# Optimization experiments

Hardware: AMD Instinct MI355X
Metric: run time of the kernel (lower is better)

## Reference

```python
import functools
import jax, jax.numpy as jnp
from jax import lax

D_MODEL = 1024
BATCH = 8
SEQ = 2048
DEPTH = 1
DEC_BATCH = 128
DEC_SEQ = 4
PAST_LEN = 8192
PAGE_SIZE = 128

RET_HEADS = 4
RET_DK = 128
RET_DV = 256
RET_CHUNK = 128
MLA_HEADS = 8
MLA_Q_LORA = 384
MLA_KV_LORA = 256
MLA_D_NOPE = 128
MLA_D_ROPE = 64
MLA_D_V = 128
MLA_Q_BLOCK = 128
N_MEM = 256
X_HEADS = 4
X_HD = 64
N_BRANCH = 3
D_FF = -(-8 * D_MODEL // (3 * 256)) * 256
ROPE_BASE = 10000.0
RMS_EPS = 1e-6
IN_SIZES = (RET_HEADS * RET_DK, RET_HEADS * RET_DK, RET_HEADS * RET_DV, RET_HEADS * RET_DV,
            MLA_Q_LORA, MLA_KV_LORA, MLA_D_ROPE, X_HEADS * X_HD, N_BRANCH * D_MODEL)
D_IN = (2 * RET_HEADS * RET_DK + 2 * RET_HEADS * RET_DV + MLA_Q_LORA + MLA_KV_LORA
        + MLA_D_ROPE + X_HEADS * X_HD + N_BRANCH * D_MODEL)


def rms_norm(x, g):
    xf = x.astype(jnp.float32)
    y = xf * lax.rsqrt(jnp.mean(xf * xf, axis=-1, keepdims=True) + RMS_EPS)
    return (y * g.astype(jnp.float32)).astype(x.dtype)


def rope(x, pos):
    half = x.shape[-1] // 2
    inv = ROPE_BASE ** (-jnp.arange(half, dtype=jnp.float32) / half)
    ang = pos.astype(jnp.float32)[:, None] * inv[None, :]
    cos, sin = jnp.cos(ang)[:, None, :], jnp.sin(ang)[:, None, :]
    xf = x.astype(jnp.float32)
    x1, x2 = xf[..., :half], xf[..., half:]
    return jnp.concatenate([x1 * cos - x2 * sin, x1 * sin + x2 * cos], axis=-1).astype(x.dtype)


def split_cols(z):
    out, off = [], 0
    for n in IN_SIZES:
        out.append(z[..., off:off + n])
        off += n
    return out


def ret_log_gamma():
    return jnp.log1p(-jnp.exp2(-5.0 - jnp.arange(RET_HEADS, dtype=jnp.float32)))


def retention_chunk(q, k, v, s):
    L = q.shape[2]
    lg = ret_log_gamma()
    i = jnp.arange(L, dtype=jnp.float32)
    diff = i[:, None] - i[None, :]
    decay = jnp.where(diff[None] >= 0, jnp.exp(jnp.maximum(diff, 0.0)[None] * lg[:, None, None]), 0.0)
    q_dec = jnp.exp((i[None, :] + 1.0) * lg[:, None])
    k_dec = jnp.exp((L - 1.0 - i[None, :]) * lg[:, None])
    inner = jnp.einsum('bhid,bhjd->bhij', q, k) * decay
    o = (jnp.einsum('bhij,bhje->bhie', inner, v)
         + jnp.einsum('bhid,bhde->bhie', q * q_dec[None, :, :, None], s))
    s_new = (s * jnp.exp(L * lg)[None, :, None, None]
             + jnp.einsum('bhjd,bhje->bhde', k * k_dec[None, :, :, None], v))
    return o, s_new


def retention_prompt(q, k, v):
    b, S = q.shape[:2]
    nc = S // RET_CHUNK

    def to_chunks(t):
        return t.reshape(b, nc, RET_CHUNK, RET_HEADS, t.shape[-1]).transpose(1, 0, 3, 2, 4)

    def step(s, xs):
        qc, kc, vc = xs
        o, s = retention_chunk(qc, kc, vc, s)
        return s, o

    s0 = jnp.zeros((b, RET_HEADS, RET_DK, RET_DV), jnp.float32)
    s_fin, o = lax.scan(step, s0, (to_chunks(q), to_chunks(k), to_chunks(v)))
    o = o.transpose(1, 0, 3, 2, 4).reshape(b, S, RET_HEADS, RET_DV)
    return o, s_fin


def retention_sample(q, k, v, s0):
    tr = lambda t: t.transpose(0, 2, 1, 3)
    o, s = retention_chunk(tr(q), tr(k), tr(v), s0)
    return tr(o), s


def mla_prompt_attend(q_lat, q_pe, ckv, kpe):
    b, S = q_lat.shape[:2]
    nb = S // MLA_Q_BLOCK
    scale = (MLA_D_NOPE + MLA_D_ROPE) ** -0.5
    kpos = jnp.arange(S)

    def blk(xs):
        ql, qp, start = xs
        s = jnp.einsum('bqhl,bkl->bhqk', ql, ckv) + jnp.einsum('bqhr,bkr->bhqk', qp, kpe)
        qpos = start + jnp.arange(MLA_Q_BLOCK)
        mask = kpos[None, :] <= qpos[:, None]
        s = jnp.where(mask, s.astype(jnp.float32) * scale, -jnp.inf)
        p = jax.nn.softmax(s, axis=-1).astype(ckv.dtype)
        return jnp.einsum('bhqk,bkl->bqhl', p, ckv)

    def to_blocks(t):
        return t.reshape(b, nb, MLA_Q_BLOCK, *t.shape[2:]).swapaxes(0, 1)

    o = lax.map(blk, (to_blocks(q_lat), to_blocks(q_pe), jnp.arange(nb) * MLA_Q_BLOCK))
    return o.swapaxes(0, 1).reshape(b, S, MLA_HEADS, MLA_KV_LORA)


def mla_sample_attend(q_lat, q_pe, ckv_new, kpe_new, ckv_past, kpe_past):
    T = q_lat.shape[1]
    P = ckv_past.shape[1]
    scale = (MLA_D_NOPE + MLA_D_ROPE) ** -0.5
    s_past = (jnp.einsum('bqhl,bkl->bhqk', q_lat, ckv_past)
              + jnp.einsum('bqhr,bkr->bhqk', q_pe, kpe_past)).astype(jnp.float32) * scale
    s_new = (jnp.einsum('bqhl,bkl->bhqk', q_lat, ckv_new)
             + jnp.einsum('bqhr,bkr->bhqk', q_pe, kpe_new)).astype(jnp.float32) * scale
    causal = jnp.arange(T)[None, :] <= jnp.arange(T)[:, None]
    s_new = jnp.where(causal, s_new, -jnp.inf)
    p = jax.nn.softmax(jnp.concatenate([s_past, s_new], axis=-1), axis=-1)
    p_past = p[..., :P].astype(ckv_past.dtype)
    p_new = p[..., P:].astype(ckv_new.dtype)
    return (jnp.einsum('bhqk,bkl->bqhl', p_past, ckv_past)
            + jnp.einsum('bhqk,bkl->bqhl', p_new, ckv_new))


def mem_kv(mem, p):
    b, m, _ = mem.shape
    mn = rms_norm(mem, p['norm_mem'])
    k = (mn @ p['w_mem_k']).reshape(b, m, X_HEADS, X_HD)
    v = (mn @ p['w_mem_v']).reshape(b, m, X_HEADS, X_HD)
    return k, v


def mem_attend(q, mk, mv):
    s = jnp.einsum('bshd,bmhd->bhsm', q, mk).astype(jnp.float32) * (X_HD ** -0.5)
    p = jax.nn.softmax(s, axis=-1).astype(mv.dtype)
    return jnp.einsum('bhsm,bmhd->bshd', p, mv)


def decoder_layer(x, pos, mem_k, mem_v, p, ret_fn, mla_fn):
    b, s, _ = x.shape
    u = rms_norm(x, p['norm_mix_pre'])
    rq, rk, rv, rg, cq, ckv, kpe, xq, gates = split_cols(u @ p['w_in'])

    rq = rope(rq.reshape(b, s, RET_HEADS, RET_DK), pos).astype(jnp.float32)
    rk = rope(rk.reshape(b, s, RET_HEADS, RET_DK), pos).astype(jnp.float32) * (RET_DK ** -0.5)
    rv = rv.reshape(b, s, RET_HEADS, RET_DV).astype(jnp.float32)
    o_ret, ret_state = ret_fn(rq, rk, rv)
    o_ret = o_ret * lax.rsqrt(jnp.mean(o_ret * o_ret, axis=-1, keepdims=True) + RMS_EPS)
    o_ret = (jax.nn.silu(rg.astype(jnp.float32)) * o_ret.reshape(b, s, RET_HEADS * RET_DV)).astype(x.dtype)
    a_ret = o_ret @ p['w_ret_o']

    cq = rms_norm(cq, p['norm_q_lat'])
    q = (cq @ p['w_uq']).reshape(b, s, MLA_HEADS, MLA_D_NOPE + MLA_D_ROPE)
    q_nope, q_pe = q[..., :MLA_D_NOPE], rope(q[..., MLA_D_NOPE:], pos)
    q_lat = jnp.einsum('bshd,hld->bshl', q_nope, p['w_uk'])
    ckv = rms_norm(ckv, p['norm_kv_lat'])
    kpe = rope(kpe[:, :, None, :], pos)[:, :, 0, :]
    o_lat = mla_fn(q_lat, q_pe, ckv, kpe)
    o_mla = jnp.einsum('bshl,hld->bshd', o_lat, p['w_uv']).reshape(b, s, MLA_HEADS * MLA_D_V)
    a_mla = o_mla @ p['w_mla_o']

    o_x = mem_attend(xq.reshape(b, s, X_HEADS, X_HD), mem_k, mem_v).reshape(b, s, X_HEADS * X_HD)
    a_x = o_x @ p['w_x_o']

    g = jax.nn.sigmoid(gates.astype(jnp.float32)).reshape(b, s, N_BRANCH, D_MODEL)
    mixed = (g[:, :, 0] * a_ret + g[:, :, 1] * a_mla + g[:, :, 2] * a_x).astype(x.dtype)
    h = x + rms_norm(mixed @ p['w_out'], p['norm_mix_post'])
    f = rms_norm(h, p['norm_ffn_pre'])
    f = (jax.nn.silu(f @ p['w_ffn_gate']) * (f @ p['w_ffn_up'])) @ p['w_ffn_down']
    y = h + rms_norm(f, p['norm_ffn_post'])
    return y, ret_state, ckv, kpe


def setup_inputs(seed: int = 0) -> dict:
    key = jax.random.key(seed)
    ks = jax.random.split(key, 32)
    n_pages = PAST_LEN // PAGE_SIZE
    n_used = DEC_BATCH * n_pages
    n_pool = n_used + max(1, n_used // 4)

    def nrm(i, shape, scale=1.0):
        return jax.random.normal(ks[i], shape, jnp.float32) * scale

    def gain(i, n):
        return 1.0 + nrm(i, (DEPTH, n), 0.05)

    page_table = jax.random.permutation(ks[5], n_pool)[:n_used].reshape(DEC_BATCH, n_pages).astype(jnp.int32)
    return {
        'x_prompt': nrm(0, (BATCH, SEQ, D_MODEL)),
        'x_sample': nrm(1, (DEC_BATCH, DEC_SEQ, D_MODEL)),
        'mem_prompt': nrm(2, (BATCH, N_MEM, D_MODEL)),
        'cache_ckv': nrm(3, (DEPTH, n_pool, PAGE_SIZE, MLA_KV_LORA)),
        'cache_kpe': nrm(4, (DEPTH, n_pool, PAGE_SIZE, MLA_D_ROPE)),
        'page_table': page_table,
        'state_ret': nrm(6, (DEPTH, DEC_BATCH, RET_HEADS, RET_DK, RET_DV), 0.5),
        'cache_mem_k': nrm(7, (DEPTH, DEC_BATCH, N_MEM, X_HEADS, X_HD)),
        'cache_mem_v': nrm(8, (DEPTH, DEC_BATCH, N_MEM, X_HEADS, X_HD)),
        'norm_mix_pre': gain(9, D_MODEL),
        'norm_mix_post': gain(10, D_MODEL),
        'norm_ffn_pre': gain(11, D_MODEL),
        'norm_ffn_post': gain(12, D_MODEL),
        'norm_mem': gain(13, D_MODEL),
        'norm_q_lat': gain(14, MLA_Q_LORA),
        'norm_kv_lat': gain(15, MLA_KV_LORA),
        'w_in': nrm(16, (DEPTH, D_MODEL, D_IN), D_MODEL ** -0.5),
        'w_uq': nrm(17, (DEPTH, MLA_Q_LORA, MLA_HEADS * (MLA_D_NOPE + MLA_D_ROPE)), MLA_Q_LORA ** -0.5),
        'w_uk': nrm(18, (DEPTH, MLA_HEADS, MLA_KV_LORA, MLA_D_NOPE), MLA_KV_LORA ** -0.5),
        'w_uv': nrm(19, (DEPTH, MLA_HEADS, MLA_KV_LORA, MLA_D_V), MLA_KV_LORA ** -0.5),
        'w_mem_k': nrm(20, (DEPTH, D_MODEL, X_HEADS * X_HD), D_MODEL ** -0.5),
        'w_mem_v': nrm(21, (DEPTH, D_MODEL, X_HEADS * X_HD), D_MODEL ** -0.5),
        'w_ret_o': nrm(22, (DEPTH, RET_HEADS * RET_DV, D_MODEL), (RET_HEADS * RET_DV) ** -0.5),
        'w_mla_o': nrm(23, (DEPTH, MLA_HEADS * MLA_D_V, D_MODEL), (MLA_HEADS * MLA_D_V) ** -0.5),
        'w_x_o': nrm(24, (DEPTH, X_HEADS * X_HD, D_MODEL), (X_HEADS * X_HD) ** -0.5),
        'w_out': nrm(25, (DEPTH, D_MODEL, D_MODEL), D_MODEL ** -0.5),
        'w_ffn_gate': nrm(26, (DEPTH, D_MODEL, D_FF), D_MODEL ** -0.5),
        'w_ffn_up': nrm(27, (DEPTH, D_MODEL, D_FF), D_MODEL ** -0.5),
        'w_ffn_down': nrm(28, (DEPTH, D_FF, D_MODEL), D_FF ** -0.5),
    }


def reference(x_prompt, x_sample, mem_prompt, cache_ckv, cache_kpe, page_table, state_ret,
              cache_mem_k, cache_mem_v, norm_mix_pre, norm_mix_post, norm_ffn_pre, norm_ffn_post,
              norm_mem, norm_q_lat, norm_kv_lat, w_in, w_uq, w_uk, w_uv, w_mem_k, w_mem_v,
              w_ret_o, w_mla_o, w_x_o, w_out, w_ffn_gate, w_ffn_up, w_ffn_down):
    db = x_sample.shape[0]
    past_len = page_table.shape[1] * cache_ckv.shape[2]
    pos_p = jnp.arange(x_prompt.shape[1])
    pos_s = past_len + jnp.arange(x_sample.shape[1])

    y_prompt, y_sample = x_prompt, x_sample
# ... rest of the reference not shown
```

## Files before the change

kernel.hip:

```cpp
#include <hip/hip_runtime.h>
#include <cstdio>
#include <cstdint>

#ifndef PROBE_DUP
#define PROBE_DUP -1
#endif
#ifndef PROBE_SUB
#define PROBE_SUB 0xff
#endif
#ifndef MK_ONE_LAUNCH
#define MK_ONE_LAUNCH 1
#endif

#define LAS __attribute__((address_space(3)))
#define GAS __attribute__((address_space(1)))
#define DI __device__ __forceinline__
typedef float f32x4 __attribute__((ext_vector_type(4)));
typedef __bf16 bf16x2_t __attribute__((ext_vector_type(2)));
typedef float f32x2_t __attribute__((ext_vector_type(2)));
DI unsigned cvtpk(float lo, float hi) { f32x2_t v = {lo, hi}; bf16x2_t b = __builtin_convertvector(v, bf16x2_t); return __builtin_bit_cast(unsigned, b); }

namespace {
constexpr int DM = 1024, NB = 8, SEQ = 2048, NP = NB * SEQ, DB = 128, DS = 4, NS = DB * DS, NT = NP + NS;
constexpr int PAST = 8192, PAGE = 128, NPAGES = PAST / PAGE;
// ... 638 lines not shown
#pragma unroll
                for (int i = 0; i < 16; ++i) st[kb][i] = 0.f;
#pragma unroll
                for (int g_ = 0; g_ < KS / 4; ++g_) { bf16x8 kf[4];
#pragma unroll
                    for (int j = 0; j < 4; ++j) kf[j] = *(const LAS bf16x8*)(kb_ + ((32 * kb + l31) * KP + 16 * (4 * g_ + j) + 8 * h) * 2);
#pragma unroll
                    for (int j = 0; j < 4; ++j) st[kb] = MFMA32(kf[j], qf[4 * g_ + j], st[kb]);
                    __builtin_amdgcn_sched_barrier(0); }
            }
            if (CAUSAL && 64 * t + 63 > qpos0 + 32 * w) {
#pragma unroll
                for (int kb = 0; kb < 2; ++kb)
#pragma unroll
                    for (int i = 0; i < 16; ++i) { const int key = 64 * t + 32 * kb + crow(i, h); st[kb][i] = key <= qmine ? st[kb][i] : -INFINITY; }
            }
            float mx = -INFINITY;
#pragma unroll
            for (int kb = 0; kb < 2; ++kb)
#pragma unroll
                for (int i = 0; i < 16; ++i) mx = fmaxf(mx, st[kb][i]);
            mx = fmaxf(mx, __shfl_xor(mx, 32));
            const float mn = fmaxf(m, mx);
            { const float alpha = __builtin_amdgcn_exp2f((m - mn) * c2);
                lsum *= alpha;
#pragma unroll
                for (int b = 0; b < NBLK; ++b)
#pragma unroll
                    for (int i = 0; i < 16; ++i) o[b][i] *= alpha;
                m = mn;
            }
            const float nmc = -mn * c2;
            float ps = 0.f;
#pragma unroll
            for (int kb = 0; kb < 2; ++kb)
#pragma unroll
                for (int i = 0; i < 16; ++i) { const float p = __builtin_amdgcn_exp2f(__builtin_fmaf(st[kb][i], c2, nmc)); st[kb][i] = p; ps += p; }
            lsum += ps;
            bf16x8 pf[4];
#pragma unroll
            for (int ks = 0; ks < 4; ++ks) { const int kb = ks >> 1, s2 = ks & 1; u32x4_t pk;
                pk.x = cvtpk(st[kb][8 * s2 + 0], st[kb][8 * s2 + 1]); pk.y = cvtpk(st[kb][8 * s2 + 2], st[kb][8 * s2 + 3]);
                pk.z = cvtpk(st[kb][8 * s2 + 4], st[kb][8 * s2 + 5]); pk.w = cvtpk(st[kb][8 * s2 + 6], st[kb][8 * s2 + 7]); pf[ks] = __builtin_bit_cast(bf16x8, pk); }
            __builtin_amdgcn_sched_barrier(0);
#pragma unroll
            for (int b = 0; b < NBLK; ++b) { bf16x8 vf[4];
#pragma unroll
                for (int ks = 0; ks < 4; ++ks) { const LAS unsigned char* a_ = vb_ + ((32 * b + l31) * VP + 16 * ks + 4 * h) * 2;
                    const s16x4 lo = *(const LAS s16x4*)a_, hi = *(const LAS s16x4*)(a_ + 16);
                    vf[ks] = __builtin_shufflevector(lo, hi, 0, 1, 2, 3, 4, 5, 6, 7); }
#pragma unroll
                for (int ks = 0; ks < 4; ++ks) o[b] = MFMA32(vf[ks], pf[ks], o[b]);
                __builtin_amdgcn_sched_barrier(0); }
        }
        if (t + 1 < ntiles) FL_STORE(buf ^ 1);
        __syncthreads();
    }
#undef FL_LOAD
#undef FL_STORE
    lsum += __shfl_xor(lsum, 32);
    const float inv = 1.f / lsum;
    bf16_t* orow = O + (size_t)(32 * w + l31) * ldo;
#pragma unroll
    for (int b = 0; b < NBLK; ++b)
#pragma unroll
        for (int g = 0; g < 4; ++g) { u32x2_t pk; pk.x = cvtpk(o[b][4 * g + 0] * inv, o[b][4 * g + 1] * inv); pk.y = cvtpk(o[b][4 * g + 2] * inv, o[b][4 * g + 3] * inv);
            *(u32x2_t*)(orow + 32 * b + 8 * g + 4 * h) = pk; }
}
struct SrcMlaP { const bf16_t* kn; const bf16_t* kpe; const bf16_t* vt; const bf16_t* qraw; const bf16_t* qpe; int b, hh; size_t row0;
    DI bf16x8 qfrag(int r, int s_, int h8) const { return s_ < 8 ? *(const bf16x8*)(qraw + (row0 + r) * 1536 + hh * DQH + 16 * s_ + 8 * h8) : *(const bf16x8*)(qpe + (row0 + r) * 512 + hh * DROPE + 16 * (s_ - 8) + 8 * h8); }
    DI u32x4_t kpiece(int key, int d8) const { const size_t row = (size_t)b * SEQ + key;
        return d8 < 16 ? *(const u32x4_t*)(kn + row * 1024 + hh * DNOPE + d8 * 8) : *(const u32x4_t*)(kpe + row * DROPE + (d8 - 16) * 8); }
    DI u32x4_t vpiece(int dv, int key0) const { return *(const u32x4_t*)(vt + (size_t)(hh * DVH + dv) * NP + (size_t)b * SEQ + key0); } };
struct SrcMemP { const bf16_t* mk; const bf16_t* mvt; const bf16_t* xq; int b, hh; size_t row0;
    DI bf16x8 qfrag(int r, int s_, int h8) const { return *(const bf16x8*)(xq + (row0 + r) * ZLD + hh * XHD + 16 * s_ + 8 * h8); }
    DI u32x4_t kpiece(int key, int d8) const { return *(const u32x4_t*)(mk + ((size_t)b * NMEM + key) * 256 + hh * XHD + d8 * 8); }
    DI u32x4_t vpiece(int dv, int key0) const { return *(const u32x4_t*)(mvt + (size_t)(hh * XHD + dv) * (NB * NMEM) + (size_t)b * NMEM + key0); } };


DI void ret_chunk_state(const bf16_t* __restrict__ RVT, const bf16_t* __restrict__ RKtT, float* __restrict__ UT, int b, int h, int c) {
    const int tid = threadIdx.x, lane = tid & 63, w = __builtin_amdgcn_readfirstlane(tid >> 6), l31 = lane & 31, hh = lane >> 5;
    const size_t tok0 = (size_t)b * SEQ + c * 128;
    f32x16 acc[4];
#pragma unroll
    for (int kb = 0; kb < 4; ++kb)
#pragma unroll
        for (int i = 0; i < 16; ++i) acc[kb][i] = 0.f;
    const bf16_t* ap = RVT + (size_t)(h * RDV + 32 * w + l31) * NT + tok0 + 8 * hh;
    const bf16_t* bp = RKtT + (size_t)(h * RDK + l31) * NP + tok0 + 8 * hh;
#pragma unroll
    for (int s_ = 0; s_ < 8; ++s_) { const bf16x8 a = *(const bf16x8*)(ap + 16 * s_);
#pragma unroll
        for (int kb = 0; kb < 4; ++kb) { const bf16x8 bfr = *(const bf16x8*)(bp + (size_t)(32 * kb) * NP + 16 * s_); acc[kb] = MFMA32(a, bfr, acc[kb]); } }
    float* u = UT + (size_t)(((b * RH + h) * 16) + c) * 32768;
#pragma unroll
    for (int kb = 0; kb < 4; ++kb)
#pragma unroll
        for (int i = 0; i < 16; ++i) u[(32 * w + crow(i, hh)) * RDK + 32 * kb + l31] = acc[kb][i];
}
DI void ret_chunk_out(const bf16_t* __restrict__ RQt, const bf16_t* __restrict__ RKt, const bf16_t* __restrict__ RVT, const bf16_t* __restrict__ SPT, float* __restrict__ ORET, int b, int h, int c) {
    const int tid = threadIdx.x, lane = tid & 63, w = __builtin_amdgcn_readfirstlane(tid >> 6), l31 = lane & 31, hh = lane >> 5;
    const int ib = w & 3, vh = w >> 2;
    const size_t tok0 = (size_t)b * SEQ + c * 128;
    bf16x8 qf[8];
    { const bf16_t* qp = RQt + (tok0 + 32 * ib + l31) * 512 + h * RDK + 8 * hh;
#pragma unroll
      for (int s_ = 0; s_ < 8; ++s_) qf[s_] = *(const bf16x8*)(qp + 16 * s_); }
    f32x16 o[4];
#pragma unroll
    for (int blk = 0; blk < 4; ++blk)
#pragma unroll
        for (int i = 0; i < 16; ++i) o[blk][i] = 0.f;
    const bf16_t* vbase = RVT + (size_t)(h * RDV + 32 * (4 * vh) + l31) * NT + tok0 + 4 * hh;
#pragma unroll 1
    for (int jb = 0; jb <= ib; ++jb) {
        f32x16 x;
#pragma unroll
        for (int i = 0; i < 16; ++i) x[i] = 0.f;
        const bf16_t* kp = RKt + (tok0 + 32 * jb + l31) * 512 + h * RDK + 8 * hh;
#pragma unroll
        for (int s_ = 0; s_ < 8; ++s_) { const bf16x8 kf = *(const bf16x8*)(kp + 16 * s_); x = MFMA32(kf, qf[s_], x); }
        if (jb == ib) {
#pragma unroll
            for (int i = 0; i < 16; ++i) x[i] = (crow(i, hh) <= l31) ? x[i] : 0.f;
        }
#pragma unroll
        for (int s2 = 0; s2 < 2; ++s2) {
            u32x4_t pk; pk.x = cvtpk(x[8 * s2 + 0], x[8 * s2 + 1]); pk.y = cvtpk(x[8 * s2 + 2], x[8 * s2 + 3]); pk.z = cvtpk(x[8 * s2 + 4], x[8 * s2 + 5]); pk.w = cvtpk(x[8 * s2 + 6], x[8 * s2 + 7]);
            const bf16x8 pa = __builtin_bit_cast(bf16x8, pk);
#pragma unroll
            for (int blk = 0; blk < 4; ++blk) { const bf16_t* vp = vbase + (size_t)(32 * blk) * NT + 32 * jb + 16 * s2;
                const s16x4 lo = *(const s16x4*)vp, hi = *(const s16x4*)(vp + 8);
                const bf16x8 vf = __builtin_shufflevector(lo, hi, 0, 1, 2, 3, 4, 5, 6, 7);
                o[blk] = MFMA32(pa, vf, o[blk]); }
        }
    }
    const bf16_t* sp = SPT + (size_t)(((b * RH + h) * 16) + c) * 32768 + (size_t)(32 * (4 * vh) + l31) * RDK + 8 * hh;
#pragma unroll
    for (int s_ = 0; s_ < 8; ++s_)
#pragma unroll
        for (int blk = 0; blk < 4; ++blk) { const bf16x8 sf = *(const bf16x8*)(sp + (size_t)(32 * blk) * RDK + 16 * s_); o[blk] = MFMA32(qf[s_], sf, o[blk]); }
#pragma unroll
    for (int blk = 0; blk < 4; ++blk)
#pragma unroll
        for (int i = 0; i < 16; ++i) ORET[(tok0 + 32 * ib + crow(i, hh)) * 1024 + h * RDV + 32 * (4 * vh + blk) + l31] = o[blk][i];
}


typedef short v4i16_t __attribute__((ext_vector_type(4)));
DI s16x4 vtr(const LAS unsigned char* p) { return __builtin_bit_cast(s16x4, __builtin_amdgcn_ds_read_tr16_b64_v4i16((LAS v4i16_t*)p)); }
constexpr int MS_NSPLIT = 2, MS_KEYS = PAST / MS_NSPLIT, MS_TILES = MS_KEYS / 64;
DI void mla_sample_unit(LAS unsigned char* lds, const float* __restrict__ cckv, const float* __restrict__ ckpe, const int* __restrict__ pt,
                        const bf16_t* __restrict__ QLATb, const bf16_t* __restrict__ QPEb, float* __restrict__ PO, float* __restrict__ PML, int b, int split, float c2) {
    constexpr int KP = 328, KBYTES = 64 * KP * 2;
    const int tid = threadIdx.x, lane = tid & 63, w = __builtin_amdgcn_readfirstlane(tid >> 6), l31 = lane & 31, hh = lane >> 5;
    bf16x8 qf[20];
    { const int t = l31 >> 3, head = l31 & 7;
      const bf16_t* ql = QLATb + (size_t)(b * DS + t) * 2048 + head * KVL + 8 * hh;
      const bf16_t* qp = QPEb + (size_t)(NP + b * DS + t) * 512 + head * DROPE + 8 * hh;
#pragma unroll
      for (int s_ = 0; s_ < 16; ++s_) qf[s_] = *(const bf16x8*)(ql + 16 * s_);
#pragma unroll
      for (int s_ = 0; s_ < 4; ++s_) qf[16 + s_] = *(const bf16x8*)(qp + 16 * s_); }
    f32x16 o;
#pragma unroll
    for (int i = 0; i < 16; ++i) o[i] = 0.f;
    float m = -INFINITY, lsum = 0.f;
    f32x4 cr[8], pr[2];
#define MS_LOAD(t_) do { const int key0_ = split * MS_KEYS + 64 * (t_); const size_t rowb_ = (size_t)pt[b * NPAGES + (key0_ >> 7)] * PAGE + (key0_ & (PAGE - 1)); \
        _Pragma("unroll") for (int i_ = 0; i_ < 8; ++i_) { const int pc_ = tid + i_ * NTHREADS; cr[i_] = __builtin_nontemporal_load((const f32x4*)(cckv + (rowb_ + (pc_ >> 6)) * KVL + 4 * (pc_ & 63))); } \
        _Pragma("unroll") for (int i_ = 0; i_ < 2; ++i_) { const int pc_ = tid + i_ * NTHREADS; pr[i_] = __builtin_nontemporal_load((const f32x4*)(ckpe + (rowb_ + (pc_ >> 4)) * DROPE + 4 * (pc_ & 15))); } } while (0)
#define MS_STORE(buf_) do { \
        _Pragma("unroll") for (int i_ = 0; i_ < 8; ++i_) { const int pc_ = tid + i_ * NTHREADS; *(LAS u32x2_t*)(lds + (buf_) * KBYTES + ((pc_ >> 6) * KP + 4 * (pc_ & 63)) * 2) = (u32x2_t){cvtpk(cr[i_][0], cr[i_][1]), cvtpk(cr[i_][2], cr[i_][3])}; } \
        _Pragma("unroll") for (int i_ = 0; i_ < 2; ++i_) { const int pc_ = tid + i_ * NTHREADS; *(LAS u32x2_t*)(lds + (buf_) * KBYTES + ((pc_ >> 4) * KP + KVL + 4 * (pc_ & 15)) * 2) = (u32x2_t){cvtpk(pr[i_][0], pr[i_][1]), cvtpk(pr[i_][2], pr[i_][3])}; } } while (0)
    __syncthreads();
    MS_LOAD(0); MS_STORE(0);
    __syncthreads();
    const int q4 = (lane & 15) >> 2, p4 = lane & 3, blk = (lane >> 4) & 1;
#pragma unroll 1
    for (int t = 0; t < MS_TILES; ++t) {
        const int buf = t & 1;
        if (t + 1 < MS_TILES) MS_LOAD(t + 1);
        const LAS unsigned char* kb_ = lds + buf * KBYTES;
        f32x16 st[2];
#pragma unroll
        for (int kb = 0; kb < 2; ++kb) {
#pragma unroll
            for (int i = 0; i < 16; ++i) st[kb][i] = 0.f;
#pragma unroll
            for (int g_ = 0; g_ < 5; ++g_) { bf16x8 kf[4];
#pragma unroll
                for (int j = 0; j < 4; ++j) kf[j] = *(const LAS bf16x8*)(kb_ + ((32 * kb + l31) * KP + 16 * (4 * g_ + j) + 8 * hh) * 2);
#pragma unroll
                for (int j = 0; j < 4; ++j) st[kb] = MFMA32(kf[j], qf[4 * g_ + j], st[kb]);
                __builtin_amdgcn_sched_barrier(0); }
        }
        float mx = -INFINITY;
#pragma unroll
        for (int kb = 0; kb < 2; ++kb)
#pragma unroll
            for (int i = 0; i < 16; ++i) mx = fmaxf(mx, st[kb][i]);
        mx = fmaxf(mx, __shfl_xor(mx, 32));
        const float mn = fmaxf(m, mx);
        if (__builtin_amdgcn_ballot_w64(mn > m) != 0ull) {
            const float alpha = __builtin_amdgcn_exp2f((m - mn) * c2);
            lsum *= alpha;
#pragma unroll
            for (int i = 0; i < 16; ++i) o[i] *= alpha;
            m = mn;
        }
        const float nmc = -mn * c2;
        float ps = 0.f;
#pragma unroll
        for (int kb = 0; kb < 2; ++kb)
#pragma unroll
            for (int i = 0; i < 16; ++i) { const float p = __builtin_amdgcn_exp2f(__builtin_fmaf(st[kb][i], c2, nmc)); st[kb][i] = p; ps += p; }
        lsum += ps;
        bf16x8 vf[4];
#pragma unroll
        for (int ks = 0; ks < 4; ++ks) { const LAS unsigned char* a_ = kb_ + ((16 * ks + 4 * hh + q4) * KP + 32 * w + 16 * blk + 4 * p4) * 2;
            const s16x4 lo = vtr(a_), hi = vtr(a_ + 8 * KP * 2);
            vf[ks] = __builtin_shufflevector(lo, hi, 0, 1, 2, 3, 4, 5, 6, 7); }
#pragma unroll
        for (int ks = 0; ks < 4; ++ks) { const int kb = ks >> 1, s2 = ks & 1; u32x4_t pk;
            pk.x = cvtpk(st[kb][8 * s2 + 0], st[kb][8 * s2 + 1]); pk.y = cvtpk(st[kb][8 * s2 + 2], st[kb][8 * s2 + 3]);
            pk.z = cvtpk(st[kb][8 * s2 + 4], st[kb][8 * s2 + 5]); pk.w = cvtpk(st[kb][8 * s2 + 6], st[kb][8 * s2 + 7]);
            o = MFMA32(vf[ks], __builtin_bit_cast(bf16x8, pk), o); }
        if (t + 1 < MS_TILES) MS_STORE(buf ^ 1);
        __syncthreads();
    }
#undef MS_LOAD
#undef MS_STORE
    lsum += __shfl_xor(lsum, 32);
    const int item = b * MS_NSPLIT + split;
    if (w == 0 && lane < 32) { PML[(item * 32 + lane) * 2] = m * c2; PML[(item * 32 + lane) * 2 + 1] = lsum; }
#pragma unroll
    for (int i = 0; i < 16; ++i) PO[((size_t)item * 32 + l31) * KVL + 32 * w + crow(i, hh)] = o[i];
}


struct RetItem { int b, h, c, vh; };
DI RetItem ret_item(int it) { RetItem r; r.vh = it & 1; r.c = (it >> 1) & 15; r.h = (it >> 5) & 3; r.b = it >> 7; return r; }
DI void ret_out_phase(LAS unsigned char* lds, const bf16_t* __restrict__ RQt, const bf16_t* __restrict__ RKt, const bf16_t* __restrict__ RVT, const bf16_t* __restrict__ SPT, float* __restrict__ ORET, int bid, int G) {
    constexpr int PITCH = 136, TILE = 128 * PITCH * 2;
    const int tid = threadIdx.x, lane = tid & 63, w = __builtin_amdgcn_readfirstlane(tid >> 6), l31 = lane & 31, hh = lane >> 5;
    const int ib = w & 3, dq = w >> 2;
    u32x4_t st[12];
#define RO_LOAD(it_) do { const RetItem q_ = ret_item(it_); const size_t tok0_ = (size_t)q_.b * SEQ + q_.c * 128; \
        _Pragma("unroll") for (int i_ = 0; i_ < 12; ++i_) { const int p_ = tid + i_ * NTHREADS, tl_ = p_ >> 11, row_ = (p_ >> 4) & 127, c16_ = p_ & 15; const bf16_t* src_; \
            if (tl_ == 0) src_ = RKt + (tok0_ + row_) * 512 + q_.h * RDK + 8 * c16_; \
            else if (tl_ == 1) src_ = RVT + (size_t)(q_.h * RDV + 128 * q_.vh + row_) * NT + tok0_ + 8 * c16_; \
            else src_ = SPT + (size_t)(((q_.b * RH + q_.h) * 16) + q_.c) * 32768 + (size_t)(128 * q_.vh + row_) * RDK + 8 * c16_; \
            st[i_] = *(const u32x4_t*)src_; } } while (0)
#define RO_STORE() do { _Pragma("unroll") for (int i_ = 0; i_ < 12; ++i_) { const int p_ = tid + i_ * NTHREADS, tl_ = p_ >> 11, row_ = (p_ >> 4) & 127, c16_ = p_ & 15; \
            *(LAS u32x4_t*)(lds + tl_ * TILE + (row_ * PITCH + 8 * c16_) * 2) = st[i_]; } } while (0)
    int it = bid;
    if (it < NB * RH * 16 * 2) RO_LOAD(it);
    for (; it < NB * RH * 16 * 2; it += G) {
        const RetItem q = ret_item(it); const size_t tok0 = (size_t)q.b * SEQ + q.c * 128;
        __syncthreads();
        RO_STORE();
        bf16x8 qf[8];
        { const bf16_t* qp = RQt + (tok0 + 32 * ib + l31) * 512 + q.h * RDK + 8 * hh;
#pragma unroll
          for (int s_ = 0; s_ < 8; ++s_) qf[s_] = *(const bf16x8*)(qp + 16 * s_); }
        __syncthreads();
        if (it + G < NB * RH * 16 * 2) RO_LOAD(it + G);
        const LAS unsigned char* Kl = lds; const LAS unsigned char* Vl = lds + TILE; const LAS unsigned char* Sl = lds + 2 * TILE;
        f32x16 o[2];
#pragma unroll
        for (int blk = 0; blk < 2; ++blk)
#pragma unroll
            for (int i = 0; i < 16; ++i) o[blk][i] = 0.f;
#pragma unroll 1
        for (int jb = 0; jb <= ib; ++jb) {
            f32x16 x;
#pragma unroll
            for (int i = 0; i < 16; ++i) x[i] = 0.f;
#pragma unroll
            for (int s_ = 0; s_ < 8; ++s_) { const bf16x8 kf = *(const LAS bf16x8*)(Kl + ((32 * jb + l31) * PITCH + 16 * s_ + 8 * hh) * 2); x = MFMA32(kf, qf[s_], x); }
            if (jb == ib) {
#pragma unroll
                for (int i = 0; i < 16; ++i) x[i] = (crow(i, hh) <= l31) ? x[i] : 0.f;
            }
#pragma unroll
            for (int s2 = 0; s2 < 2; ++s2) {
                u32x4_t pk; pk.x = cvtpk(x[8 * s2 + 0], x[8 * s2 + 1]); pk.y = cvtpk(x[8 * s2 + 2], x[8 * s2 + 3]); pk.z = cvtpk(x[8 * s2 + 4], x[8 * s2 + 5]); pk.w = cvtpk(x[8 * s2 + 6], x[8 * s2 + 7]);
                const bf16x8 pa = __builtin_bit_cast(bf16x8, pk);
#pragma unroll
                for (int blk = 0; blk < 2; ++blk) { const LAS unsigned char* vp = Vl + ((64 * dq + 32 * blk + l31) * PITCH + 32 * jb + 16 * s2 + 4 * hh) * 2;
                    const s16x4 lo = *(const LAS s16x4*)vp, hi = *(const LAS s16x4*)(vp + 16);
                    o[blk] = MFMA32(pa, __builtin_shufflevector(lo, hi, 0, 1, 2, 3, 4, 5, 6, 7), o[blk]); }
            }
        }
#pragma unroll
        for (int s_ = 0; s_ < 8; ++s_)
#pragma unroll
            for (int blk = 0; blk < 2; ++blk) { const bf16x8 sf = *(const LAS bf16x8*)(Sl + ((64 * dq + 32 * blk + l31) * PITCH + 16 * s_ + 8 * hh) * 2); o[blk] = MFMA32(qf[s_], sf, o[blk]); }
#pragma unroll
        for (int blk = 0; blk < 2; ++blk)
#pragma unroll
            for (int i = 0; i < 16; ++i) ORET[(tok0 + 32 * ib + crow(i, hh)) * 1024 + q.h * RDV + 128 * q.vh + 64 * dq + 32 * blk + l31] = o[blk][i];
    }
#undef RO_LOAD
#undef RO_STORE
}


DI void ret_state_phase(LAS unsigned char* lds, const bf16_t* __restrict__ RVT, const bf16_t* __restrict__ RKtT, float* __restrict__ UT, int bid, int G) {
    constexpr int PITCH = 136;
    const int tid = threadIdx.x, lane = tid & 63, w = __builtin_amdgcn_readfirstlane(tid >> 6), l31 = lane & 31, hh = lane >> 5;
    u32x4_t st[12];
#define RS_LOAD(it_) do { const int c_ = (it_) & 15, h_ = ((it_) >> 4) & 3, b_ = (it_) >> 6; const size_t tok0_ = (size_t)b_ * SEQ + c_ * 128; \
        _Pragma("unroll") for (int i_ = 0; i_ < 12; ++i_) { const int p_ = tid + i_ * NTHREADS, row_ = p_ >> 4, c16_ = p_ & 15; \
            const bf16_t* src_ = row_ < 256 ? RVT + (size_t)(h_ * RDV + row_) * NT + tok0_ + 8 * c16_ : RKtT + (size_t)(h_ * RDK + (row_ - 256)) * NP + tok0_ + 8 * c16_; \
            st[i_] = *(const u32x4_t*)src_; } } while (0)
    int it = bid;
    if (it < NB * RH * 16) RS_LOAD(it);
    for (; it < NB * RH * 16; it += G) {
        __syncthreads();
#pragma unroll
        for (int i = 0; i < 12; ++i) { const int p = tid + i * NTHREADS; *(LAS u32x4_t*)(lds + ((p >> 4) * PITCH + 8 * (p & 15)) * 2) = st[i]; }
        __syncthreads();
        if (it + G < NB * RH * 16) RS_LOAD(it + G);
        f32x16 acc[4];
#pragma unroll
        for (int kb = 0; kb < 4; ++kb)
#pragma unroll
            for (int i = 0; i < 16; ++i) acc[kb][i] = 0.f;
#pragma unroll
        for (int s_ = 0; s_ < 8; ++s_) { const bf16x8 a = *(const LAS bf16x8*)(lds + ((32 * w + l31) * PITCH + 16 * s_ + 8 * hh) * 2);
#pragma unroll
            for (int kb = 0; kb < 4; ++kb) { const bf16x8 b_ = *(const LAS bf16x8*)(lds + ((256 + 32 * kb + l31) * PITCH + 16 * s_ + 8 * hh) * 2); acc[kb] = MFMA32(a, b_, acc[kb]); } }
        float* u = UT + (size_t)it * 32768;
#pragma unroll
        for (int kb = 0; kb < 4; ++kb)
#pragma unroll
            for (int i = 0; i < 16; ++i) u[(32 * w + crow(i, hh)) * RDK + 32 * kb + l31] = acc[kb][i];
    }
#undef RS_LOAD
}

struct QPtr { const float* p; DI float operator()(int d) const { return p[d]; } };
struct QMla { const float* ql; const float* qp; DI float operator()(int d) const { return d < KVL ? ql[d] : qp[d - KVL]; } };
DI void rms_row(const float* x, const float* g, float* o, int n, int lane) {
    float s = 0.f;
    for (int i = lane; i < n; i += 64) { const float v = x[i]; s += v * v; }
    const float r = rsqrtf(wave_sum(s) / (float)n + EPS);
    for (int i = lane; i < n; i += 64) o[i] = x[i] * r * g[i];
}

DI void rms_row_bf16(const float* x, const float* g, bf16_t* o, int n, int lane) {
    float s = 0.f;
    for (int i = lane; i < n; i += 64) { const float v = x[i]; s += v * v; }
    const float r = rsqrtf(wave_sum(s) / (float)n + EPS);
    for (int i = lane; i < n; i += 64) o[i] = f2bf(x[i] * r * g[i]);
}
#define GEMM_PHASE(EPI, ...) pg8::gemm_phase<EPI, pg8::StaticOrder, true, true>(__VA_ARGS__)
#define GEMM_SPLIT(...) pg8::gemm_phase<pg8::EpiPart, pg8::SplitOrder, true, true>(__VA_ARGS__)
__global__ void __launch_bounds__(NTHREADS, 2) fwd_kernel(Args args) {
    extern __shared__ __attribute__((aligned(16))) unsigned char lds_raw[];
    LAS unsigned char* ldsb = (LAS unsigned char*)lds_raw;
    LAS float* lds = (LAS float*)ldsb;
    volatile LAS unsigned* MISC = (volatile LAS unsigned*)(ldsb + MISC_OFF);
    const int tid = threadIdx.x, lane = tid & 63, wave = tid >> 6;
    const int G = gridDim.x, bid = blockIdx.x;
    const int gw = bid * NWAVES + wave, NGW = G * NWAVES;
    unsigned char* ws = args.ws;
    float* out = args.out;
    const int lo = args.ph_lo, hi = args.ph_hi;

    if (tid < 64) MISC[tid] = 0u;
    __syncthreads();
    XcdBarrier bar; bar.bar = (unsigned*)(ws + WS_CTL) + CW_BAR; bar.x = 0; bar.st = MISC;
    if (hi - lo > 1) bar = xcd_barrier_post((unsigned*)(ws + WS_CTL) + CW_BAR, MISC);
#define IN(k) (lo <= (k) && (k) < hi)
#define SEAM(k) do { if (IN(k) && IN((k) + 1)) xcd_barrier(bar); } while (0)

#define x_prompt ((const float*)(args.in[0]))
#define x_sample ((const float*)(args.in[1]))
#define mem_prompt ((const float*)(args.in[2]))
// ... 726 lines not shown
```

Before: 1.555 ms.

## Split MLA sample QK across waves with LDS score exchange and deeper prefetch

Restructures the MLA decode attention tile loop. Each wave now computes a 16x16 slice of the QK scores with 16x16x32 MFMAs instead of every wave redundantly computing the full 64x32 score tile, then exchanges scores through an LDS scratch buffer. This adds an extra barrier per tile. Global loads of the paged fp32 cache are double-buffered in registers so the prefetch runs two tiles ahead, the loop is unrolled by two, and the page index is made wave-uniform via readfirstlane. The aim is to remove redundant QK MFMA work and hide HBM latency, at the cost of more registers and more synchronisation.

```diff
diff --git a/kernel.hip b/kernel.hip
--- a/kernel.hip
+++ b/kernel.hip
@@ -814,54 +814,53 @@
 constexpr int MS_NSPLIT = 2, MS_KEYS = PAST / MS_NSPLIT, MS_TILES = MS_KEYS / 64;
 DI void mla_sample_unit(LAS unsigned char* lds, const float* __restrict__ cckv, const float* __restrict__ ckpe, const int* __restrict__ pt,
                         const bf16_t* __restrict__ QLATb, const bf16_t* __restrict__ QPEb, float* __restrict__ PO, float* __restrict__ PML, int b, int split, float c2) {
-    constexpr int KP = 328, KBYTES = 64 * KP * 2;
-    const int tid = threadIdx.x, lane = tid & 63, w = __builtin_amdgcn_readfirstlane(tid >> 6), l31 = lane & 31, hh = lane >> 5;
-    bf16x8 qf[20];
-    { const int t = l31 >> 3, head = l31 & 7;
-      const bf16_t* ql = QLATb + (size_t)(b * DS + t) * 2048 + head * KVL + 8 * hh;
-      const bf16_t* qp = QPEb + (size_t)(NP + b * DS + t) * 512 + head * DROPE + 8 * hh;
-#pragma unroll
-      for (int s_ = 0; s_ < 16; ++s_) qf[s_] = *(const bf16x8*)(ql + 16 * s_);
-#pragma unroll
-      for (int s_ = 0; s_ < 4; ++s_) qf[16 + s_] = *(const bf16x8*)(qp + 16 * s_); }
+    constexpr int KP = 328, KBYTES = 64 * KP * 2, SP = 68;
+    LAS float* Sc = (LAS float*)(lds + 2 * KBYTES);
+    const int tid = threadIdx.x, lane = tid & 63, w = __builtin_amdgcn_readfirstlane(tid >> 6), l31 = lane & 31, hh = lane >> 5, l15 = lane & 15, g4 = lane >> 4;
+    const int kg = w >> 1, qg = w & 1;
+    bf16x8 qf[10];
+    { const int qi = 16 * qg + l15, t = qi >> 3, head = qi & 7;
+      const bf16_t* ql = QLATb + (size_t)(b * DS + t) * 2048 + head * KVL + 8 * g4;
+      const bf16_t* qp = QPEb + (size_t)(NP + b * DS + t) * 512 + head * DROPE + 8 * g4;
+#pragma unroll
+      for (int s_ = 0; s_ < 8; ++s_) qf[s_] = *(const bf16x8*)(ql + 32 * s_);
+#pragma unroll
+      for (int s_ = 0; s_ < 2; ++s_) qf[8 + s_] = *(const bf16x8*)(qp + 32 * s_); }
     f32x16 o;
 #pragma unroll
     for (int i = 0; i < 16; ++i) o[i] = 0.f;
     float m = -INFINITY, lsum = 0.f;
-    f32x4 cr[8], pr[2];
-#define MS_LOAD(t_) do { const int key0_ = split * MS_KEYS + 64 * (t_); const size_t rowb_ = (size_t)pt[b * NPAGES + (key0_ >> 7)] * PAGE + (key0_ & (PAGE - 1)); \
-        _Pragma("unroll") for (int i_ = 0; i_ < 8; ++i_) { const int pc_ = tid + i_ * NTHREADS; cr[i_] = __builtin_nontemporal_load((const f32x4*)(cckv + (rowb_ + (pc_ >> 6)) * KVL + 4 * (pc_ & 63))); } \
-        _Pragma("unroll") for (int i_ = 0; i_ < 2; ++i_) { const int pc_ = tid + i_ * NTHREADS; pr[i_] = __builtin_nontemporal_load((const f32x4*)(ckpe + (rowb_ + (pc_ >> 4)) * DROPE + 4 * (pc_ & 15))); } } while (0)
-#define MS_STORE(buf_) do { \
-        _Pragma("unroll") for (int i_ = 0; i_ < 8; ++i_) { const int pc_ = tid + i_ * NTHREADS; *(LAS u32x2_t*)(lds + (buf_) * KBYTES + ((pc_ >> 6) * KP + 4 * (pc_ & 63)) * 2) = (u32x2_t){cvtpk(cr[i_][0], cr[i_][1]), cvtpk(cr[i_][2], cr[i_][3])}; } \
-        _Pragma("unroll") for (int i_ = 0; i_ < 2; ++i_) { const int pc_ = tid + i_ * NTHREADS; *(LAS u32x2_t*)(lds + (buf_) * KBYTES + ((pc_ >> 4) * KP + KVL + 4 * (pc_ & 15)) * 2) = (u32x2_t){cvtpk(pr[i_][0], pr[i_][1]), cvtpk(pr[i_][2], pr[i_][3])}; } } while (0)
+    f32x4 crA[8], prA[2], crB[8], prB[2];
+    const unsigned voffc = (unsigned)(((tid >> 6) * KVL + 4 * (tid & 63)) * 4), voffp = (unsigned)(((tid >> 4) * DROPE + 4 * (tid & 15)) * 4);
+#define MS_LOAD(t_, CR_, PR_) do { const int key0_ = split * MS_KEYS + 64 * (t_); const int pg_ = __builtin_amdgcn_readfirstlane(pt[b * NPAGES + (key0_ >> 7)]); \
+        const size_t rowb_ = (size_t)pg_ * PAGE + (key0_ & (PAGE - 1)); const char* cb_ = (const char*)(cckv + rowb_ * KVL); const char* pb_ = (const char*)(ckpe + rowb_ * DROPE); \
+        _Pragma("unroll") for (int i_ = 0; i_ < 8; ++i_) CR_[i_] = __builtin_nontemporal_load((const f32x4*)(cb_ + (size_t)i_ * (8 * KVL * 4) + voffc)); \
+        _Pragma("unroll") for (int i_ = 0; i_ < 2; ++i_) PR_[i_] = __builtin_nontemporal_load((const f32x4*)(pb_ + (size_t)i_ * (32 * DROPE * 4) + voffp)); } while (0)
+#define MS_STORE(buf_, CR_, PR_) do { \
+        _Pragma("unroll") for (int i_ = 0; i_ < 8; ++i_) { const int pc_ = tid + i_ * NTHREADS; *(LAS u32x2_t*)(lds + (buf_) * KBYTES + ((pc_ >> 6) * KP + 4 * (pc_ & 63)) * 2) = (u32x2_t){cvtpk(CR_[i_][0], CR_[i_][1]), cvtpk(CR_[i_][2], CR_[i_][3])}; } \
+        _Pragma("unroll") for (int i_ = 0; i_ < 2; ++i_) { const int pc_ = tid + i_ * NTHREADS; *(LAS u32x2_t*)(lds + (buf_) * KBYTES + ((pc_ >> 4) * KP + KVL + 4 * (pc_ & 15)) * 2) = (u32x2_t){cvtpk(PR_[i_][0], PR_[i_][1]), cvtpk(PR_[i_][2], PR_[i_][3])}; } } while (0)
     __syncthreads();
-    MS_LOAD(0); MS_STORE(0);
+    MS_LOAD(0, crA, prA); MS_LOAD(1, crB, prB); MS_STORE(0, crA, prA); MS_LOAD(2, crA, prA);
     __syncthreads();
     const int q4 = (lane & 15) >> 2, p4 = lane & 3, blk = (lane >> 4) & 1;
-#pragma unroll 1
-    for (int t = 0; t < MS_TILES; ++t) {
-        const int buf = t & 1;
-        if (t + 1 < MS_TILES) MS_LOAD(t + 1);
+    auto tile = [&](const int buf) __attribute__((always_inline)) {
         const LAS unsigned char* kb_ = lds + buf * KBYTES;
-        f32x16 st[2];
-#pragma unroll
-        for (int kb = 0; kb < 2; ++kb) {
-#pragma unroll
-            for (int i = 0; i < 16; ++i) st[kb][i] = 0.f;
-#pragma unroll
-            for (int g_ = 0; g_ < 5; ++g_) { bf16x8 kf[4];
-#pragma unroll
-                for (int j = 0; j < 4; ++j) kf[j] = *(const LAS bf16x8*)(kb_ + ((32 * kb + l31) * KP + 16 * (4 * g_ + j) + 8 * hh) * 2);
-#pragma unroll
-                for (int j = 0; j < 4; ++j) st[kb] = MFMA32(kf[j], qf[4 * g_ + j], st[kb]);
-                __builtin_amdgcn_sched_barrier(0); }
-        }
+        {   f32x4 s4 = {0.f, 0.f, 0.f, 0.f};
+            const LAS unsigned char* kr_ = kb_ + ((16 * kg + l15) * KP + 8 * g4) * 2;
+#pragma unroll
+            for (int g_ = 0; g_ < 2; ++g_) { bf16x8 kf[5];
+#pragma unroll
+                for (int j = 0; j < 5; ++j) kf[j] = *(const LAS bf16x8*)(kr_ + 64 * (5 * g_ + j));
+#pragma unroll
+                for (int j = 0; j < 5; ++j) s4 = __builtin_amdgcn_mfma_f32_16x16x32_bf16(kf[j], qf[5 * g_ + j], s4, 0, 0, 0); }
+            *(LAS f32x4*)(Sc + (16 * qg + l15) * SP + 16 * kg + 4 * g4) = s4; }
+        __syncthreads();
+        f32x4 sv[8];
+#pragma unroll
+        for (int i = 0; i < 8; ++i) sv[i] = *(const LAS f32x4*)(Sc + l31 * SP + 8 * i + 4 * hh);
         float mx = -INFINITY;
 #pragma unroll
-        for (int kb = 0; kb < 2; ++kb)
-#pragma unroll
-            for (int i = 0; i < 16; ++i) mx = fmaxf(mx, st[kb][i]);
+        for (int i = 0; i < 8; ++i) mx = fmaxf(mx, fmaxf(fmaxf(sv[i][0], sv[i][1]), fmaxf(sv[i][2], sv[i][3])));
         mx = fmaxf(mx, __shfl_xor(mx, 32));
         const float mn = fmaxf(m, mx);
         if (__builtin_amdgcn_ballot_w64(mn > m) != 0ull) {
@@ -874,21 +873,28 @@
         const float nmc = -mn * c2;
         float ps = 0.f;
 #pragma unroll
-        for (int kb = 0; kb < 2; ++kb)
-#pragma unroll
-            for (int i = 0; i < 16; ++i) { const float p = __builtin_amdgcn_exp2f(__builtin_fmaf(st[kb][i], c2, nmc)); st[kb][i] = p; ps += p; }
+        for (int i = 0; i < 8; ++i)
+#pragma unroll
+            for (int e = 0; e < 4; ++e) { const float p = __builtin_amdgcn_exp2f(__builtin_fmaf(sv[i][e], c2, nmc)); sv[i][e] = p; ps += p; }
         lsum += ps;
-        bf16x8 vf[4];
 #pragma unroll
         for (int ks = 0; ks < 4; ++ks) { const LAS unsigned char* a_ = kb_ + ((16 * ks + 4 * hh + q4) * KP + 32 * w + 16 * blk + 4 * p4) * 2;
             const s16x4 lo = vtr(a_), hi = vtr(a_ + 8 * KP * 2);
-            vf[ks] = __builtin_shufflevector(lo, hi, 0, 1, 2, 3, 4, 5, 6, 7); }
-#pragma unroll
-        for (int ks = 0; ks < 4; ++ks) { const int kb = ks >> 1, s2 = ks & 1; u32x4_t pk;
-            pk.x = cvtpk(st[kb][8 * s2 + 0], st[kb][8 * s2 + 1]); pk.y = cvtpk(st[kb][8 * s2 + 2], st[kb][8 * s2 + 3]);
-            pk.z = cvtpk(st[kb][8 * s2 + 4], st[kb][8 * s2 + 5]); pk.w = cvtpk(st[kb][8 * s2 + 6], st[kb][8 * s2 + 7]);
-            o = MFMA32(vf[ks], __builtin_bit_cast(bf16x8, pk), o); }
-        if (t + 1 < MS_TILES) MS_STORE(buf ^ 1);
+            const bf16x8 vf = __builtin_shufflevector(lo, hi, 0, 1, 2, 3, 4, 5, 6, 7); u32x4_t pk;
+            pk.x = cvtpk(sv[2 * ks][0], sv[2 * ks][1]); pk.y = cvtpk(sv[2 * ks][2], sv[2 * ks][3]);
+            pk.z = cvtpk(sv[2 * ks + 1][0], sv[2 * ks + 1][1]); pk.w = cvtpk(sv[2 * ks + 1][2], sv[2 * ks + 1][3]);
+            o = MFMA32(vf, __builtin_bit_cast(bf16x8, pk), o); }
+    };
+    static_assert(MS_TILES % 2 == 0 && MS_TILES >= 4 && 2 * KBYTES + 32 * SP * 4 <= MISC_OFF, "mla_sample_unit pipeline");
+#pragma unroll 1
+    for (int t = 0; t < MS_TILES; t += 2) {
+        tile(0);
+        MS_STORE(1, crB, prB);
+        if (t + 3 < MS_TILES) MS_LOAD(t + 3, crB, prB);
+        __syncthreads();
+        tile(1);
+        if (t + 2 < MS_TILES) { MS_STORE(0, crA, prA); }
+        if (t + 4 < MS_TILES) MS_LOAD(t + 4, crA, prA);
         __syncthreads();
     }
 #undef MS_LOAD
```

New measurement: 1.532 ms. About the same (-1.4%).
